# Optimization experiments

Hardware: AMD Instinct MI355X
Metric: run time of the kernel (lower is better)

Reference implementation:

```python
import jax, jax.numpy as jnp
from jax import lax

D_MODEL = 1024
BATCH = 1
SEQ = 16384
DEPTH = 1
DEC_BATCH = 16
DEC_SEQ = 32
PAST_LEN = 1024

CHUNK = 64
Q_BLOCK = 128

A_HEADS = 8
A_HEAD_DIM = 64
D_A = A_HEADS * A_HEAD_DIM
DECAY_LORA = 64
AAA_LORA = 64
GATE_LORA = 128
A_COLS = 3 * D_A + DECAY_LORA + AAA_LORA + GATE_LORA
A_SPLITS = (D_A, 2 * D_A, 3 * D_A, 3 * D_A + DECAY_LORA, 3 * D_A + DECAY_LORA + AAA_LORA)
LNX_EPS = A_HEAD_DIM * 1e-5

B_HEADS = 8
Q_LORA = 256
KV_LORA = 128
NOPE_DIM = 64
ROPE_DIM = 32
V_DIM = 64
D_B = B_HEADS * V_DIM
B_COLS = Q_LORA + KV_LORA + ROPE_DIM
ROPE_BASE = 10000.0
ATTN_SCALE = (NOPE_DIM + ROPE_DIM) ** -0.5
RMS_EPS = 1e-6

GATE_COLS = 2 * D_MODEL
N_IN = A_COLS + B_COLS + GATE_COLS

D_FF = -(-8 * D_MODEL // (3 * 256)) * 256
LN_EPS = 1e-5
DN_ALPHA = (2 * DEPTH) ** 0.25
DN_BETA = (8 * DEPTH) ** -0.25


def layer_norm(x, g, b):
    xf = x.astype(jnp.float32)
    mu = jnp.mean(xf, -1, keepdims=True)
    var = jnp.mean(jnp.square(xf - mu), -1, keepdims=True)
    return ((xf - mu) * lax.rsqrt(var + LN_EPS)).astype(x.dtype) * g + b


def rms_norm(x, g):
    xf = x.astype(jnp.float32)
    return (xf * lax.rsqrt(jnp.mean(xf * xf, -1, keepdims=True) + RMS_EPS)).astype(x.dtype) * g


def apply_rope(x, pos):
    half = ROPE_DIM // 2
    inv = ROPE_BASE ** (-jnp.arange(half, dtype=jnp.float32) / half)
    ang = pos.astype(jnp.float32)[:, None] * inv
    shape = (ang.shape[0],) + (1,) * (x.ndim - 3) + (half,)
    cos, sin = jnp.cos(ang).reshape(shape), jnp.sin(ang).reshape(shape)
    x1 = x[..., :half].astype(jnp.float32)
    x2 = x[..., half:].astype(jnp.float32)
    return jnp.concatenate([x1 * cos - x2 * sin, x1 * sin + x2 * cos], -1).astype(x.dtype)


def in_projection(x, w_in):
    p = x @ w_in
    return p[..., :A_COLS], p[..., A_COLS:A_COLS + B_COLS], p[..., A_COLS + B_COLS:]


def wkv_scan(r, w, k, v, aa, bb, s0):
    def step(S, inp):
        r_t, w_t, k_t, v_t, a_t, b_t = inp
        sa = jnp.einsum('bhvk,bhk->bhv', S, a_t)
        S = S * w_t[:, :, None, :] + sa[..., None] * b_t[:, :, None, :] + v_t[..., None] * k_t[:, :, None, :]
        return S, jnp.einsum('bhvk,bhk->bhv', S, r_t)
    xs = tuple(jnp.moveaxis(t, 1, 0) for t in (r, w, k, v, aa, bb))
    s_last, y = lax.scan(step, s0, xs)
    return s_last, jnp.moveaxis(y, 0, 1)


def rwkv_branch(p_a, shift_prev, wkv_prev, mu_shift, w0, w_w2, a0, w_a2, w_g2, k_k, k_a, r_k, lnx_g, lnx_b):
    B, T, _ = p_a.shape
    f32 = jnp.float32
    prev = jnp.concatenate([shift_prev.astype(p_a.dtype), p_a[:, :-1]], axis=1)
    xs = p_a + (prev - p_a) * mu_shift
    r, k, v, wd, ad, gd = jnp.split(xs, A_SPLITS, axis=-1)
    logw = -jax.nn.softplus(-(w0 + jnp.tanh(wd) @ w_w2).astype(f32)) - 0.5
    decay = jnp.exp(-jnp.exp(logw))
    a = jax.nn.sigmoid((a0 + ad @ w_a2).astype(f32))
    g = jax.nn.sigmoid(gd) @ w_g2
    heads = lambda t: t.astype(f32).reshape(B, T, A_HEADS, A_HEAD_DIM)
    kk = heads(k * k_k)
    kk = kk / jnp.maximum(jnp.linalg.norm(kk, axis=-1, keepdims=True), 1e-12)
    a_h = heads(a)
    k_h = heads(k.astype(f32) * (1.0 + (a - 1.0) * k_a.astype(f32)))
    r_h, v_h = heads(r), heads(v)
    s_last, y = wkv_scan(r_h, heads(decay), k_h, v_h, -kk, kk * a_h, wkv_prev.astype(f32))
    mu = jnp.mean(y, -1, keepdims=True)
    var = jnp.mean(jnp.square(y - mu), -1, keepdims=True)
    yn = ((y - mu) * lax.rsqrt(var + LNX_EPS)).reshape(B, T, D_A).astype(p_a.dtype) * lnx_g + lnx_b
    bonus = (jnp.sum(r_h * k_h * r_k.astype(f32), -1, keepdims=True) * v_h).reshape(B, T, D_A)
    out = (yn + bonus.astype(p_a.dtype)) * g
    return out, p_a[:, -1:], s_last.astype(wkv_prev.dtype)


def mla_project(p_b, pos, q_norm_g, w_uq, kv_norm_g):
    B, T, _ = p_b.shape
    cq = rms_norm(p_b[..., :Q_LORA], q_norm_g)
    ckv = rms_norm(p_b[..., Q_LORA:Q_LORA + KV_LORA], kv_norm_g)
    kpe = apply_rope(p_b[..., Q_LORA + KV_LORA:], pos)
    q = (cq @ w_uq).reshape(B, T, B_HEADS, NOPE_DIM + ROPE_DIM)
    return q[..., :NOPE_DIM], apply_rope(q[..., NOPE_DIM:], pos), ckv, kpe


def mla_expand(ckv, w_ukv):
    B, S, _ = ckv.shape
    kv = (ckv @ w_ukv).reshape(B, S, B_HEADS, NOPE_DIM + V_DIM)
    return kv[..., :NOPE_DIM], kv[..., NOPE_DIM:]


def attend(q_nope, q_pe, k_nope, k_pe, v, allowed):
    s = jnp.einsum('bqhd,bkhd->bhqk', q_nope, k_nope) + jnp.einsum('bqhr,bkr->bhqk', q_pe, k_pe)
    s = s.astype(jnp.float32) * ATTN_SCALE
    if allowed is not None:
        s = jnp.where(allowed, s, -jnp.inf)
    p = jax.nn.softmax(s, axis=-1).astype(v.dtype)
    return jnp.einsum('bhqk,bkhd->bqhd', p, v)


def mla_prompt_attention(q_nope, q_pe, k_nope, k_pe, v):
    B, S = q_nope.shape[:2]
    nb = S // Q_BLOCK
    blocks = lambda t: jnp.moveaxis(t.reshape((B, nb, Q_BLOCK) + t.shape[2:]), 1, 0)
    key_chunk = jnp.arange(S) // CHUNK

    def one_block(args):
        i, qn, qp = args
        q_chunk = (i * Q_BLOCK + jnp.arange(Q_BLOCK)) // CHUNK
        allowed = key_chunk[None, :] <= q_chunk[:, None]
        return attend(qn, qp, k_nope, k_pe, v, allowed)

    out = lax.map(one_block, (jnp.arange(nb), blocks(q_nope), blocks(q_pe)))
    return jnp.moveaxis(out, 0, 1).reshape(B, S, D_B)


def merge_and_channel_mix(x, y_a, y_b, g_cols, b_gate, w_o, ln1_g, ln1_b, w_gu, w_down, ln2_g, ln2_b):
    gates = jax.nn.sigmoid(g_cols + b_gate)
    m = gates[..., :D_MODEL] * y_a + gates[..., D_MODEL:] * y_b
    h = layer_norm(DN_ALPHA * x + m @ w_o, ln1_g, ln1_b)
    gu = h @ w_gu
    f = (jax.nn.silu(gu[..., :D_FF]) * gu[..., D_FF:]) @ w_down
    return layer_norm(DN_ALPHA * h + f, ln2_g, ln2_b)


def setup_inputs(seed: int = 0) -> dict:
    key = jax.random.key(seed)
    ks = iter(jax.random.split(key, 48))
    nrm = lambda shape, scale: jax.random.normal(next(ks), shape, jnp.float32) * scale
    return {
        "x_prompt": nrm((BATCH, SEQ, D_MODEL), 1.0),
        "x_sample": nrm((DEC_BATCH, DEC_SEQ, D_MODEL), 1.0),
        "cache_ckv": nrm((DEC_BATCH, PAST_LEN, KV_LORA), 1.0),
        "cache_kpe": nrm((DEC_BATCH, PAST_LEN, ROPE_DIM), 1.0),
        "state_wkv": nrm((DEC_BATCH, A_HEADS, A_HEAD_DIM, A_HEAD_DIM), 0.5),
        "state_shift": nrm((DEC_BATCH, 1, A_COLS), 1.0),
        "w_in": nrm((D_MODEL, N_IN), D_MODEL ** -0.5),
        "mu_shift": jax.random.uniform(next(ks), (A_COLS,), jnp.float32),
        "w0": nrm((D_A,), 0.5) - 0.5,
        "w_w2": nrm((DECAY_LORA, D_A), 0.1 * DECAY_LORA ** -0.5),
        "a0": nrm((D_A,), 0.5),
        "w_a2": nrm((AAA_LORA, D_A), 0.1 * AAA_LORA ** -0.5),
        "w_g2": nrm((GATE_LORA, D_A), GATE_LORA ** -0.5),
        "k_k": 0.85 + nrm((D_A,), 0.05),
        "k_a": 1.0 + nrm((D_A,), 0.05),
        "r_k": nrm((A_HEADS, A_HEAD_DIM), 0.1),
        "lnx_g": 1.0 + nrm((D_A,), 0.05),
        "lnx_b": nrm((D_A,), 0.02),
        "w_pa": nrm((D_A, D_MODEL), D_A ** -0.5),
        "q_norm_g": 1.0 + nrm((Q_LORA,), 0.05),
        "w_uq": nrm((Q_LORA, B_HEADS * (NOPE_DIM + ROPE_DIM)), Q_LORA ** -0.5),
        "kv_norm_g": 1.0 + nrm((KV_LORA,), 0.05),
        "w_ukv": nrm((KV_LORA, B_HEADS * (NOPE_DIM + V_DIM)), KV_LORA ** -0.5),
        "w_pb": nrm((D_B, D_MODEL), D_B ** -0.5),
        "b_gate": nrm((GATE_COLS,), 0.01),
        "w_o": nrm((D_MODEL, D_MODEL), DN_BETA * D_MODEL ** -0.5),
        "ln1_g": 1.0 + nrm((D_MODEL,), 0.05),
        "ln1_b": nrm((D_MODEL,), 0.02),
        "w_gu": nrm((D_MODEL, 2 * D_FF), D_MODEL ** -0.5),
        "w_down": nrm((D_FF, D_MODEL), DN_BETA * D_FF ** -0.5),
        "ln2_g": 1.0 + nrm((D_MODEL,), 0.05),
        "ln2_b": nrm((D_MODEL,), 0.02),
    }


def reference(x_prompt, x_sample, cache_ckv, cache_kpe, state_wkv, state_shift,
              w_in, mu_shift, w0, w_w2, a0, w_a2, w_g2, k_k, k_a, r_k, lnx_g, lnx_b, w_pa,
              q_norm_g, w_uq, kv_norm_g, w_ukv, w_pb,
              b_gate, w_o, ln1_g, ln1_b, w_gu, w_down, ln2_g, ln2_b):
    rwkv_w = (mu_shift, w0, w_w2, a0, w_a2, w_g2, k_k, k_a, r_k, lnx_g, lnx_b)
    tail_w = (b_gate, w_o, ln1_g, ln1_b, w_gu, w_down, ln2_g, ln2_b)

    y_prompt = x_prompt
    ckv_p = kpe_p = wkv_p = shift_p = None
    for _ in range(DEPTH):
        Bp, Tp, _ = y_prompt.shape
        pa, pb, pg = in_projection(y_prompt, w_in)
        shift0 = jnp.zeros((Bp, 1, A_COLS), y_prompt.dtype)
        wkv0 = jnp.zeros((Bp, A_HEADS, A_HEAD_DIM, A_HEAD_DIM), y_prompt.dtype)
        ya_p, shift_p, wkv_p = rwkv_branch(pa, shift0, wkv0, *rwkv_w)
        pos_p = jnp.arange(Tp)
        qn, qp, ckv_p, kpe_p = mla_project(pb, pos_p, q_norm_g, w_uq, kv_norm_g)
        kn, vv = mla_expand(ckv_p, w_ukv)
        yb_p = mla_prompt_attention(qn, qp, kn, kpe_p, vv)
        y_prompt = merge_and_channel_mix(y_prompt, ya_p @ w_pa, yb_p @ w_pb, pg, *tail_w)

    y_sample = x_sample
    ckv_s = kpe_s = wkv_s = shift_s = None
    for _ in range(DEPTH):
        Bs, Ts, _ = y_sample.shape
        pa, pb, pg = in_projection(y_sample, w_in)
        ya_s, shift_s, wkv_s = rwkv_branch(pa, state_shift, state_wkv, *rwkv_w)
        pos_s = PAST_LEN + jnp.arange(Ts)
        qn, qp, ckv_s, kpe_s = mla_project(pb, pos_s, q_norm_g, w_uq, kv_norm_g)
        ckv_all = jnp.concatenate([cache_ckv.astype(ckv_s.dtype), ckv_s], axis=1)
        kpe_all = jnp.concatenate([cache_kpe.astype(kpe_s.dtype), kpe_s], axis=1)
        kn, vv = mla_expand(ckv_all, w_ukv)
        yb_s = attend(qn, qp, kn, kpe_all, vv, None).reshape(Bs, Ts, D_B)
        y_sample = merge_and_channel_mix(y_sample, ya_s @ w_pa, yb_s @ w_pb, pg, *tail_w)

    return (y_prompt, y_sample, ckv_p, kpe_p, wkv_p, shift_p, ckv_s, kpe_s, wkv_s, shift_s)
```

## Files before the change

### kernel.hip

```cpp
#include <hip/hip_runtime.h>
#include <hip/hip_cooperative_groups.h>
#include <cstdio>
#include <cstdint>
namespace cg = cooperative_groups;


#ifndef PROBE_DUP
#define PROBE_DUP -1
#endif
#ifndef MULTI_LAUNCH
#define MULTI_LAUNCH 0
#endif

#define DI __device__ __forceinline__
typedef unsigned short bf16_t;
typedef short bf16x8 __attribute__((ext_vector_type(8)));
typedef short s16x4 __attribute__((ext_vector_type(4)));
typedef float f32x16 __attribute__((ext_vector_type(16)));
typedef float f32x4 __attribute__((ext_vector_type(4)));
typedef float f32x2 __attribute__((ext_vector_type(2)));
typedef unsigned u32x4 __attribute__((ext_vector_type(4)));
typedef unsigned u32x2 __attribute__((ext_vector_type(2)));
typedef __bf16 bf2_t __attribute__((ext_vector_type(2)));

// ... 559 lines not shown
      }
      if (lane < 16) {
        const float o1 = k1[q] * rc[q] - k2[q] * rs_[q], o2 = k1[q] * rs_[q] + k2[q] * rc[q];
        float* dst = (t < NP) ? p.out + F_KPEP + (size_t)t * 32 : p.out + F_KPES + (size_t)(t - NP) * 32;
        dst[lane] = o1; dst[16 + lane] = o2;
        bf16_t* kp = (bf16_t*)(ws + O_KPEB) + (size_t)slot_of_token(t) * 32;
        kp[lane] = f2bf(o1); kp[16 + lane] = f2bf(o2);
      }
    }
  }
  __syncthreads();
  const int w = wave, cb = 64 * w;
  {
    int r = (tidx() & 31);
    f32x16 acc[3];
    mm32<3, 16>(lds + L2_CQ, 528, (const bf16_t*)(ws + O_WUQ) + (size_t)(96 * w) * 256, 256, lane, acc);
    bf16_t* Q = (bf16_t*)((unsigned char*)p.out + OO_Q);
    const int j = r & 15;
#pragma unroll
    for (int i = 0; i < 16; ++i) {
      const int t = t0 + crow(i, h);
      const float own = acc[2][i], oth = __shfl_xor(own, 16);
      const float c = rope[t * 32 + j], sn = rope[t * 32 + 16 + j];
      acc[2][i] = (r < 16) ? own * c - oth * sn : oth * sn + own * c;
    }
    stage_store16<3>(lds + L2B_STG + w * (32 * 208), lane, Q + (size_t)t0 * 768 + 96 * w, 768, [&](int nt, int i) { return f2bf(acc[nt][i] * QSCALE); });
  }
  __syncthreads();
  kv_expand(p, lds, w, lane, slot_of_token(t0));
  __syncthreads();
}

DI void p2_cache_tile(const Params& p, unsigned char* lds, int ctile) {
  const int tid = tidx(), wave = __builtin_amdgcn_readfirstlane(tid >> 6), lane = tid & 63;
  const int b = ctile >> 5, j0 = (ctile & 31) * 32;
  {
    const int row = tid >> 4, c = (tid & 15) * 8;
    const float* src = p.in[2] + ((size_t)(b * PAST + j0 + row)) * 128 + c;
    f32x4 a = *(const f32x4*)src, d = *(const f32x4*)(src + 4);
    float f[8] = {a[0], a[1], a[2], a[3], d[0], d[1], d[2], d[3]};
    *(u32x4*)(lds + L2_CKV + row * 272 + c * 2) = pack8(f);
  }
  __syncthreads();
  kv_expand(p, lds, wave, lane, NP + b * SKV + j0);
  __syncthreads();
}

DI void phase2(const Params& p, unsigned char* lds) {
  constexpr int NTT = NT / 32, NCT = DB * PAST / 32;
  {
    bf16_t* vT = (bf16_t*)((unsigned char*)p.out + OO_VT);
    for (int id = blockIdx.x * NTHREADS + tidx(); id < 8 * 64 * 64; id += gridDim.x * NTHREADS) vT[(size_t)(id >> 6) * NKVP + NKV + (id & 63)] = 0;
  }
  unsigned* ctr2 = (unsigned*)(p.ws + O_CTR) + 16;
  volatile int* s_itemp = (volatile int*)(lds + LDS_CTRL);
  for (;;) {
    if (tidx() == 0) *s_itemp = (int)atomicAdd(ctr2, 1u);
    __syncthreads();
    const int item = *s_itemp;
    __syncthreads();
    if (item >= 2 * NTT + NCT) break;
    if (item < NTT) p2_token_tile_b(p, lds, item);
    else if (item < 2 * NTT) p2_token_tile_a(p, lds, item - NTT);
    else p2_cache_tile(p, lds, item - 2 * NTT);
  }
}

constexpr int AT_KSTRIDE = 208, AT_VSTRIDE = 136, AT_KBYTES = 64 * AT_KSTRIDE, AT_STAGE = AT_KBYTES + 64 * AT_VSTRIDE;

DI void attn_item(const Params& p, unsigned char* lds, int hd, int qtok0, int nact, int slot0, int ntiles, int nvalid, bool causal) {
  const int tid = tidx(), wave = __builtin_amdgcn_readfirstlane(tid >> 6), lane = tid & 63, r = lane & 31, h = lane >> 5;
  const bf16_t* Q = (const bf16_t*)((const unsigned char*)p.out + OO_Q);
  const bf16_t* knb = (const bf16_t*)(p.ws + O_KNB) + (size_t)hd * NKVP * 64;
  const bf16_t* kpeb = (const bf16_t*)(p.ws + O_KPEB);
  const bf16_t* vT = (const bf16_t*)((const unsigned char*)p.out + OO_VT) + (size_t)hd * 64 * NKVP;
  bf16_t* YB = (bf16_t*)(p.ws + O_YB);
  const bool active = wave < nact;
  const int qtok = qtok0 + 32 * wave;
  const int wlim = !active ? 0 : (causal ? (qtok >> 6) + 1 : ntiles);
  bf16x8 qf[6];
  if (active) {
#pragma unroll
    for (int ks = 0; ks < 6; ++ks) qf[ks] = *(const bf16x8*)(Q + (size_t)(qtok + r) * 768 + 96 * hd + ks * 16 + h * 8);
  } else {
#pragma unroll
    for (int ks = 0; ks < 6; ++ks) qf[ks] = (bf16x8){0, 0, 0, 0, 0, 0, 0, 0};
  }
  f32x16 o0, o1;
#pragma unroll
  for (int i = 0; i < 16; ++i) { o0[i] = 0.f; o1[i] = 0.f; }
  float mrun = 0.f, lsum = 0.f;
  const int k_key = tid >> 3, k_ch = tid & 7;
  const int pe_key = (tid & 255) >> 2, pe_ch = tid & 3;
  const int v_dim = tid >> 3, v_ch = tid & 7;
  u32x4 rk, rpe, rv;
  auto gload = [&](int kt) {
    const int s = slot0 + kt * 64;
    rk = *(const u32x4*)(knb + (size_t)(s + k_key) * 64 + k_ch * 8);
    if (tid < 256) rpe = *(const u32x4*)(kpeb + (size_t)(s + pe_key) * 32 + pe_ch * 8);
    rv = *(const u32x4*)(vT + (size_t)v_dim * NKVP + s + v_ch * 8);
  };
  auto lstore = [&](int buf) {
    unsigned char* b = lds + buf * AT_STAGE;
    *(u32x4*)(b + k_key * AT_KSTRIDE + k_ch * 16) = rk;
    if (tid < 256) *(u32x4*)(b + pe_key * AT_KSTRIDE + 128 + pe_ch * 16) = rpe;
    u32x2 lo = {rv[0], rv[1]}, hi = {rv[2], rv[3]};
    *(u32x2*)(b + AT_KBYTES + v_dim * AT_VSTRIDE + v_ch * 16) = lo;
    *(u32x2*)(b + AT_KBYTES + v_dim * AT_VSTRIDE + v_ch * 16 + 8) = hi;
  };
  gload(0); lstore(0);
  __syncthreads();
  for (int kt = 0; kt < ntiles; ++kt) {
    const bool more = kt + 1 < ntiles;
    if (more) gload(kt + 1);
    if (kt < wlim) {
      const unsigned char* kb = lds + (kt & 1) * AT_STAGE;
      const unsigned char* vb = kb + AT_KBYTES;
      f32x16 s0, s1;
      const float nm = -mrun;
#pragma unroll
      for (int i = 0; i < 16; ++i) { s0[i] = nm; s1[i] = nm; }
#pragma unroll
      for (int ks = 0; ks < 6; ++ks) {
        const bf16x8 a0 = *(const bf16x8*)(kb + r * AT_KSTRIDE + ks * 32 + h * 16);
        const bf16x8 a1 = *(const bf16x8*)(kb + (32 + r) * AT_KSTRIDE + ks * 32 + h * 16);
        s0 = MFMA32(a0, qf[ks], s0);
        s1 = MFMA32(a1, qf[ks], s1);
      }
      if (kt * 64 + 64 > nvalid) {
#pragma unroll
        for (int i = 0; i < 16; ++i) {
          const int key = kt * 64 + crow(i, h);
          if (key >= nvalid) s0[i] = -1e30f;
          if (key + 32 >= nvalid) s1[i] = -1e30f;
        }
      }
      float mx = s0[0];
#pragma unroll
      for (int i = 1; i < 16; ++i) mx = fmaxf(mx, s0[i]);
#pragma unroll
      for (int i = 0; i < 16; ++i) mx = fmaxf(mx, s1[i]);
      mx = fmaxf(mx, __shfl_xor(mx, 32));
      const bool far = fabsf(mx) > 20.f && mx > -1e29f;
      if (__builtin_amdgcn_ballot_w64(far) != 0ull) {
        const float delta = far ? mx : 0.f;
        const float alpha = __builtin_amdgcn_exp2f(-delta);
        mrun += delta; lsum *= alpha;
#pragma unroll
        for (int i = 0; i < 16; ++i) { o0[i] *= alpha; o1[i] *= alpha; s0[i] -= delta; s1[i] -= delta; }
      }
      float rs = 0.f;
#pragma unroll
      for (int i = 0; i < 16; ++i) { s0[i] = __builtin_amdgcn_exp2f(s0[i]); rs += s0[i]; }
#pragma unroll
      for (int i = 0; i < 16; ++i) { s1[i] = __builtin_amdgcn_exp2f(s1[i]); rs += s1[i]; }
      lsum += rs;
#pragma unroll
      for (int mt = 0; mt < 2; ++mt)
#pragma unroll
        for (int s = 0; s < 2; ++s) {
          const f32x16& sv = mt ? s1 : s0;
          u32x4 pw;
          pw[0] = pk2(sv[8 * s], sv[8 * s + 1]); pw[1] = pk2(sv[8 * s + 2], sv[8 * s + 3]);
          pw[2] = pk2(sv[8 * s + 4], sv[8 * s + 5]); pw[3] = pk2(sv[8 * s + 6], sv[8 * s + 7]);
          const bf16x8 pb = __builtin_bit_cast(bf16x8, pw);
          const int kbase = mt * 32 + 16 * s + 4 * h;
          {
            const s16x4 lo = *(const s16x4*)(vb + r * AT_VSTRIDE + kbase * 2);
            const s16x4 hi = *(const s16x4*)(vb + r * AT_VSTRIDE + (kbase + 8) * 2);
            const bf16x8 av = __builtin_shufflevector(lo, hi, 0, 1, 2, 3, 4, 5, 6, 7);
            o0 = MFMA32(av, pb, o0);
          }
          {
            const s16x4 lo = *(const s16x4*)(vb + (32 + r) * AT_VSTRIDE + kbase * 2);
            const s16x4 hi = *(const s16x4*)(vb + (32 + r) * AT_VSTRIDE + (kbase + 8) * 2);
            const bf16x8 av = __builtin_shufflevector(lo, hi, 0, 1, 2, 3, 4, 5, 6, 7);
            o1 = MFMA32(av, pb, o1);
          }
        }
    }
    if (more) lstore((kt + 1) & 1);
    __syncthreads();
  }
  if (active) {
    const float lt = lsum + __shfl_xor(lsum, 32);
    const float inv = 1.f / lt;
    bf16_t* dst = YB + (size_t)(qtok + r) * 512 + hd * 64;
#pragma unroll
    for (int g = 0; g < 4; ++g) {
      u32x2 a, b;
      a[0] = pk2(o0[4 * g] * inv, o0[4 * g + 1] * inv); a[1] = pk2(o0[4 * g + 2] * inv, o0[4 * g + 3] * inv);
      b[0] = pk2(o1[4 * g] * inv, o1[4 * g + 1] * inv); b[1] = pk2(o1[4 * g + 2] * inv, o1[4 * g + 3] * inv);
      *(u32x2*)(dst + 8 * g + 4 * h) = a;
      *(u32x2*)(dst + 32 + 8 * g + 4 * h) = b;
    }
  }
}

constexpr int SC_TOK = 32, SC_ARR = SC_TOK * 64 * 4, SC_STAGE = 6 * SC_ARR;
static_assert(2 * SC_STAGE <= LDS_CTRL, "lds scan");
DI float dpp_sum8(float x) {
  x += __builtin_bit_cast(float, __builtin_amdgcn_update_dpp(0, __builtin_bit_cast(int, x), 0xB1, 0xF, 0xF, true));
  x += __builtin_bit_cast(float, __builtin_amdgcn_update_dpp(0, __builtin_bit_cast(int, x), 0x4E, 0xF, 0xF, true));
  x += __builtin_bit_cast(float, __builtin_amdgcn_update_dpp(0, __builtin_bit_cast(int, x), 0x141, 0xF, 0xF, true));
  return x;
}
DI float hsum4(f32x4 x) { return (x[0] + x[2]) + (x[1] + x[3]); }
template <bool DUAL>
DI void scan_job(const Params& p, unsigned char* lds, int head, int tok0, int nsteps, const float* init  ,
                 bf16_t* Y  , float* state_out  , bf16_t* Y2 = nullptr, float* state2 = nullptr) {
  const int tid = tidx(), wave = __builtin_amdgcn_readfirstlane(tid >> 6), lane = tid & 63;
  const bf16_t* SR = (const bf16_t*)(p.ws + O_SIN);
  const bf16_t* SK = SR + (size_t)NT * 512; const bf16_t* SV = SK + (size_t)NT * 512; const bf16_t* SA = SV + (size_t)NT * 512; const bf16_t* SB = SA + (size_t)NT * 512;
  const _Float16* SW = (const _Float16*)(SB + (size_t)NT * 512);
  u32x4 rg[3];
  auto gload = [&](int c) {
    const int tb = tok0 + c * SC_TOK;
#pragma unroll
    for (int i = 0; i < 3; ++i) {
      const int L = tid + NTHREADS * i, arr = L >> 8, tok = (L & 255) >> 3, ch = L & 7;
      const bf16_t* base = arr == 0 ? SA : arr == 1 ? SB : arr == 2 ? (const bf16_t*)SW : arr == 3 ? SK : arr == 4 ? SR : SV;
      rg[i] = *(const u32x4*)(base + (size_t)(tb + tok) * 512 + head * 64 + ch * 8);
    }
  };
  auto lstore = [&](int buf) {
    unsigned char* b = lds + buf * SC_STAGE;
#pragma unroll
    for (int i = 0; i < 3; ++i) {
      const int L = tid + NTHREADS * i, arr = L >> 8, tok = (L & 255) >> 3, ch = L & 7;
      float f[8];
      if (arr == 2) {
#pragma unroll
        for (int j = 0; j < 4; ++j) {
          const unsigned u = rg[i][j];
          f[2 * j] = (float)__builtin_bit_cast(_Float16, (unsigned short)(u & 0xffffu));
          f[2 * j + 1] = (float)__builtin_bit_cast(_Float16, (unsigned short)(u >> 16));
        }
      } else unpack8(rg[i], f);
      float* d = (float*)(b + arr * SC_ARR + tok * 256 + ch * 32);
      *(f32x4*)d = (f32x4){f[0], f[1], f[2], f[3]};
      *(f32x4*)(d + 4) = (f32x4){f[4], f[5], f[6], f[7]};
    }
  };
  const int rl = lane >> 3, c = lane & 7;
  const int vrow = 8 * wave + rl;
  f32x4 sl = {0.f, 0.f, 0.f, 0.f}, sh = {0.f, 0.f, 0.f, 0.f};
  if (init) { sl = *(const f32x4*)(init + vrow * 64 + 8 * c); sh = *(const f32x4*)(init + vrow * 64 + 8 * c + 4); }
  f32x4 tl, th;
#pragma unroll
  for (int j = 0; j < 4; ++j) { tl[j] = (8 * c + j == vrow) ? 1.f : 0.f; th[j] = (8 * c + 4 + j == vrow) ? 1.f : 0.f; }
  gload(0); lstore(0);
  __syncthreads();
  const int nch = nsteps / SC_TOK;
  for (int ci = 0; ci < nch; ++ci) {
    const bool more = ci + 1 < nch;
    if (more) gload(ci + 1);
    {
      const unsigned char* b = lds + (ci & 1) * SC_STAGE + c * 32;
      const unsigned char* bv = lds + (ci & 1) * SC_STAGE + 5 * SC_ARR + vrow * 4;
      bf16_t* yp = Y + (size_t)(tok0 + ci * SC_TOK + c) * 512 + head * 64 + vrow;
      bf16_t* yp2 = DUAL ? Y2 + (size_t)(tok0 + ci * SC_TOK + c) * 512 + head * 64 + vrow : nullptr;
      f32x4 AL[2], AH[2], BL[2], BH[2], WL[2], WH[2], KL[2], KH[2], RL[2], RH[2]; float V1[2];
#define SC_LOAD(slot, t)                                                                                                        \
      { AL[slot] = *(const f32x4*)(b + 0 * SC_ARR + (t) * 256); AH[slot] = *(const f32x4*)(b + 0 * SC_ARR + (t) * 256 + 16);    \
        BL[slot] = *(const f32x4*)(b + 1 * SC_ARR + (t) * 256); BH[slot] = *(const f32x4*)(b + 1 * SC_ARR + (t) * 256 + 16);    \
        WL[slot] = *(const f32x4*)(b + 2 * SC_ARR + (t) * 256); WH[slot] = *(const f32x4*)(b + 2 * SC_ARR + (t) * 256 + 16);    \
        KL[slot] = *(const f32x4*)(b + 3 * SC_ARR + (t) * 256); KH[slot] = *(const f32x4*)(b + 3 * SC_ARR + (t) * 256 + 16);    \
        RL[slot] = *(const f32x4*)(b + 4 * SC_ARR + (t) * 256); RH[slot] = *(const f32x4*)(b + 4 * SC_ARR + (t) * 256 + 16);    \
        V1[slot] = *(const float*)(bv + (t) * 256); }
      SC_LOAD(0, 0)
      float ysel = 0.f, ysel2 = 0.f;
#pragma unroll
      for (int t = 0; t < SC_TOK; ++t) {
        if (t + 1 < SC_TOK) SC_LOAD((t + 1) & 1, t + 1)
        const f32x4 al = AL[t & 1], ah = AH[t & 1], bl = BL[t & 1], bh = BH[t & 1], wl = WL[t & 1], wh = WH[t & 1], kl = KL[t & 1], kh = KH[t & 1], rlo = RL[t & 1], rhi = RH[t & 1];
        const float vv = V1[t & 1];
        {
          const float sa = dpp_sum8(hsum4(sl * al + sh * ah));
          sl = sl * wl + (sa * bl + vv * kl);
          sh = sh * wh + (sa * bh + vv * kh);
          const float y = dpp_sum8(hsum4(sl * rlo + sh * rhi));
          ysel = (c == (t & 7)) ? y : ysel;
          if ((t & 7) == 7) yp[(size_t)(t - 7) * 512] = f2bf(ysel);
        }
        if (DUAL) {
          const float sa = dpp_sum8(hsum4(tl * al + th * ah));
          tl = tl * wl + sa * bl;
          th = th * wh + sa * bh;
          const float y = dpp_sum8(hsum4(tl * rlo + th * rhi));
          ysel2 = (c == (t & 7)) ? y : ysel2;
          if ((t & 7) == 7) yp2[(size_t)(t - 7) * 512] = f2bf(ysel2);
        }
      }
#undef SC_LOAD
    }
    if (more) lstore((ci + 1) & 1);
    __syncthreads();
  }
  *(f32x4*)(state_out + vrow * 64 + 8 * c) = sl;
  *(f32x4*)(state_out + vrow * 64 + 8 * c + 4) = sh;
  if (DUAL) { *(f32x4*)(state2 + vrow * 64 + 8 * c) = tl; *(f32x4*)(state2 + vrow * 64 + 8 * c + 4) = th; }
}

constexpr int Q_PSCAN = 8 * SCC, Q_PATT = 512, Q_SATT = 128, Q_SSCAN = 128, Q_TOTAL = Q_PSCAN + Q_PATT + Q_SATT + Q_SSCAN;
DI void phase3(const Params& p, unsigned char* lds) {
  volatile int* s_itemp = (volatile int*)(lds + LDS_CTRL);
  unsigned* ctr = (unsigned*)(p.ws + O_CTR);
  float* Gb = (float*)((unsigned char*)p.out + OO_GH);
  float* Hb = Gb + (size_t)8 * SCC * 4096;
  bf16_t* Y = (bf16_t*)(p.ws + O_Y);
  bf16_t* E = (bf16_t*)(p.ws + O_E);
  for (;;) {
    if (tidx() == 0) *s_itemp = (int)atomicAdd(ctr, 1u);
    __syncthreads();
    const int item = *s_itemp;
    __syncthreads();
    if (item >= Q_TOTAL) break;
    if (item < Q_PSCAN) {
      const int hd = item / SCC, c = item % SCC;
      if (c == 0) scan_job<false>(p, lds, hd, 0, SCL, nullptr, Y, Hb + ((size_t)hd * SCC) * 4096);
      else scan_job<true>(p, lds, hd, c * SCL, SCL, nullptr, Y, Hb + ((size_t)hd * SCC + c) * 4096, E, Gb + ((size_t)hd * SCC + c) * 4096);
    } else if (item < Q_PSCAN + Q_PATT) {
      const int k = item - Q_PSCAN, qb = 63 - (k >> 3), hd = k & 7;
      attn_item(p, lds, hd, qb * 256, 8, 0, qb * 4 + 4, (qb * 4 + 4) * 64, true);
    } else if (item < Q_PSCAN + Q_PATT + Q_SATT) {
      const int k = item - Q_PSCAN - Q_PATT, b = k >> 3, hd = k & 7;
      attn_item(p, lds, hd, NP + b * 32, 1, NP + b * SKV, 17, SKV, false);
    } else {
      const int k = item - Q_PSCAN - Q_PATT - Q_SATT, b = k >> 3, hd = k & 7;
      scan_job<false>(p, lds, hd, NP + b * 32, 32, p.in[4] + ((size_t)b * 8 + hd) * 4096, Y, p.out + F_WKVS + ((size_t)b * 8 + hd) * 4096);
    }
  }
}

DI void phase3b(const Params& p, unsigned char* lds) {
  if (blockIdx.x >= 32) return;
  const int hd = blockIdx.x & 7, q = blockIdx.x >> 3, tid = tidx();
  const float* Gb = (const float*)((unsigned char*)p.out + OO_GH);
  const float* Hb = Gb + (size_t)8 * SCC * 4096;
  bf16_t* SST = (bf16_t*)((unsigned char*)p.out + OO_SST);
  float* S = (float*)lds;
  float* Gs = S + 16 * 65 + 3;
  Gs = (float*)lds + 1044;
  const int vl = tid >> 5, v = 16 * q + vl, k0 = (tid & 31) * 2;
  f32x2 cur = *(const f32x2*)(Hb + ((size_t)hd * SCC) * 4096 + v * 64 + k0);
  for (int c = 1; c < SCC; ++c) {
    const float* Gc = Gb + ((size_t)hd * SCC + c) * 4096;
    const f32x4 ga = *(const f32x4*)(Gc + tid * 8), gb2 = *(const f32x4*)(Gc + tid * 8 + 4);
    f32x2 o = *(const f32x2*)(Hb + ((size_t)hd * SCC + c) * 4096 + v * 64 + k0);
    __syncthreads();
    S[vl * 65 + k0] = cur[0]; S[vl * 65 + k0 + 1] = cur[1];
    *(f32x4*)(Gs + tid * 8) = ga; *(f32x4*)(Gs + tid * 8 + 4) = gb2;
    *(unsigned*)(SST + ((size_t)c * 8 + hd) * 4096 + v * 64 + k0) = pk2(cur[0], cur[1]);
    __syncthreads();
#pragma unroll 8
    for (int i = 0; i < 64; ++i) {
      const float sv = S[vl * 65 + i];
      const f32x2 g = *(const f32x2*)(Gs + i * 64 + k0);
      o[0] += sv * g[0]; o[1] += sv * g[1];
    }
    cur = o;
  }
  *(f32x2*)(p.out + F_WKVP + (size_t)hd * 4096 + v * 64 + k0) = cur;
}

DI void phase4a(const Params& p) {
  const int tid = tidx(), lane = tid & 63, r = lane & 31, hh = lane >> 5;
  const int gw = (blockIdx.x * NTHREADS + tid) >> 6, ngw = (gridDim.x * NTHREADS) >> 6;
  const bf16_t* Y = (const bf16_t*)(p.ws + O_Y);
  const bf16_t* E = (const bf16_t*)(p.ws + O_E);
  const bf16_t* SST = (const bf16_t*)((unsigned char*)p.out + OO_SST);
  const bf16_t* SV = (const bf16_t*)(p.ws + O_SIN) + 2 * (size_t)NT * 512;
  const bf16_t* G = (const bf16_t*)(p.ws + O_G);
  const float* RK = (const float*)(p.ws + O_RK);
  bf16_t* YA = (bf16_t*)(p.ws + O_YA);
  for (int task = gw; task < (NT / 32) * 8; task += ngw) {
    const int tile = task >> 3, hd = task & 7, t0 = tile * 32, t = t0 + r;
    f32x16 acc[2];
#pragma unroll
    for (int i = 0; i < 16; ++i) { acc[0][i] = 0.f; acc[1][i] = 0.f; }
    const int c = t0 < NP ? t0 / SCL : 0;
    if (c >= 1) {
      const bf16_t* sst = SST + ((size_t)c * 8 + hd) * 4096;
#pragma unroll
      for (int ks = 0; ks < 4; ++ks) {
        const bf16x8 bv = *(const bf16x8*)(E + (size_t)t * 512 + hd * 64 + ks * 16 + hh * 8);
#pragma unroll
        for (int mt = 0; mt < 2; ++mt) {
          const bf16x8 av = *(const bf16x8*)(sst + (mt * 32 + r) * 64 + ks * 16 + hh * 8);
          acc[mt] = MFMA32(av, bv, acc[mt]);
        }
      }
    }
    float sum = 0.f;
#pragma unroll
    for (int mt = 0; mt < 2; ++mt)
#pragma unroll
      for (int g = 0; g < 4; ++g) {
        const u32x2 yv = *(const u32x2*)(Y + (size_t)t * 512 + hd * 64 + mt * 32 + 8 * g + 4 * hh);
        acc[mt][4 * g] += __uint_as_float(yv[0] << 16); acc[mt][4 * g + 1] += __uint_as_float(yv[0] & 0xffff0000u);
        acc[mt][4 * g + 2] += __uint_as_float(yv[1] << 16); acc[mt][4 * g + 3] += __uint_as_float(yv[1] & 0xffff0000u);
        sum += (acc[mt][4 * g] + acc[mt][4 * g + 1]) + (acc[mt][4 * g + 2] + acc[mt][4 * g + 3]);
      }
    sum += __shfl_xor(sum, 32);
    const float mean = sum * (1.f / 64.f);
    float sq = 0.f;
#pragma unroll
    for (int mt = 0; mt < 2; ++mt)
#pragma unroll
      for (int i = 0; i < 16; ++i) { const float d = acc[mt][i] - mean; sq += d * d; }
    sq += __shfl_xor(sq, 32);
    const float rstd = rsqrtf(sq * (1.f / 64.f) + 64e-5f);
    const float bon = RK[(size_t)t * 8 + hd];
#pragma unroll
    for (int mt = 0; mt < 2; ++mt)
#pragma unroll
      for (int g = 0; g < 4; ++g) {
        const int c0 = hd * 64 + mt * 32 + 8 * g + 4 * hh;
        const size_t o = (size_t)t * 512 + c0;
        const f32x4 lg = *(const f32x4*)(p.in[16] + c0), lb = *(const f32x4*)(p.in[17] + c0);
        const u32x2 vv = *(const u32x2*)(SV + o), gg = *(const u32x2*)(G + o);
        const float vf[4] = {__uint_as_float(vv[0] << 16), __uint_as_float(vv[0] & 0xffff0000u), __uint_as_float(vv[1] << 16), __uint_as_float(vv[1] & 0xffff0000u)};
        const float gf[4] = {__uint_as_float(gg[0] << 16), __uint_as_float(gg[0] & 0xffff0000u), __uint_as_float(gg[1] << 16), __uint_as_float(gg[1] & 0xffff0000u)};
        float ov[4];
#pragma unroll
        for (int j = 0; j < 4; ++j) ov[j] = ((acc[mt][4 * g + j] - mean) * rstd * lg[j] + lb[j] + bon * vf[j]) * gf[j];
        u32x2 w; w[0] = pk2(ov[0], ov[1]); w[1] = pk2(ov[2], ov[3]);
        *(u32x2*)(YA + o) = w;
      }
  }
  conv_x(p, (bf16_t*)((unsigned char*)p.out + OO_XB), blockIdx.x * NTHREADS + tidx(), gridDim.x * NTHREADS);
}

DI bool small_tile_of_block(int& m0, int& n0) {
  const int j = blockIdx.x >> 3;
  if (gridDim.x != 256 || (blockIdx.x & 7) != (j & 7)) return false;
  m0 = NP + (j >> 3) * 128; n0 = (j & 7) * 128; return true;
}
template <int TM>
DI void p4_tile(const Params& p, unsigned char* lds, int m0, int n0) {
  const bf16_t* XB = (const bf16_t*)((unsigned char*)p.out + OO_XB);
  const bf16_t* WIN = (const bf16_t*)(p.ws + O_WIN);
  const bf16_t* YA = (const bf16_t*)(p.ws + O_YA);
  const bf16_t* YB = (const bf16_t*)(p.ws + O_YB);
  bf16_t* M = (bf16_t*)(p.ws + O_M);
  const int tid = tidx(), lane = tid & 63, h = lane >> 5, wn = __builtin_amdgcn_readfirstlane(tid >> 6) >> 2;
  f32x16 accg[TM][2], accv[TM][2];
  gemm_mainloop<TM, 2>(YB, 512, (const bf16_t*)(p.ws + O_WPB), 512, 512, m0, n0, 1024, accv, lds);
  gemm_mainloop<TM, 2>(XB, DM, WIN + (size_t)(PABC + 1024) * DM, DM, DM, m0, n0, 1024, accg, lds);
#pragma unroll
  for (int tn = 0; tn < 2; ++tn)
#pragma unroll
    for (int g = 0; g < 4; ++g) {
      const f32x4 bg = *(const f32x4*)(p.in[24] + 1024 + n0 + wn * 64 + tn * 32 + 8 * g + 4 * h);
#pragma unroll
      for (int tm = 0; tm < TM; ++tm)
#pragma unroll
        for (int j = 0; j < 4; ++j) accv[tm][tn][4 * g + j] *= sigmoidf_(accg[tm][tn][4 * g + j] + bg[j]);
      __builtin_amdgcn_sched_barrier(0);
    }
  gemm_mainloop<TM, 2>(XB, DM, WIN + (size_t)PABC * DM, DM, DM, m0, n0, 1024, accg, lds);
#pragma unroll
  for (int tn = 0; tn < 2; ++tn)
#pragma unroll
    for (int g = 0; g < 4; ++g) {
      const f32x4 bg = *(const f32x4*)(p.in[24] + n0 + wn * 64 + tn * 32 + 8 * g + 4 * h);
#pragma unroll
      for (int tm = 0; tm < TM; ++tm)
#pragma unroll
        for (int j = 0; j < 4; ++j) {
          const float e = __expf(-(accg[tm][tn][4 * g + j] + bg[j]));
          accv[tm][tn][4 * g + j] *= (1.f + e);
          accg[tm][tn][4 * g + j] = 1.f / (1.f + e);
        }
      __builtin_amdgcn_sched_barrier(0);
    }
  gemm_mainloop<TM, 2, false>(YA, 512, (const bf16_t*)(p.ws + O_WPA), 512, 512, m0, n0, 1024, accv, lds);
  epilogue_bf16<TM, 2, 128>(accv, lds, M, DM, m0, n0, DM, [&](int tm, int tn, int g, int, int) { return acc4(accg[tm][tn], g) * acc4(accv[tm][tn], g); });
}
DI void phase4(const Params& p, unsigned char* lds) {
  if (gridDim.x == 256) {
    TileIter ti; ti.init(NP / 256, 8);
    int tmi, tni;
    while (ti.next(tmi, tni)) p4_tile<2>(p, lds, tmi * 256, tni * 128);
    int m0, n0;
    if (small_tile_of_block(m0, n0)) p4_tile<1>(p, lds, m0, n0);
  } else {
    TileIter ti; ti.init(NT / 128, 8);
    int tmi, tni;
    while (ti.next(tmi, tni)) p4_tile<1>(p, lds, tmi * 128, tni * 128);
  }
}

template <int TM, int TN, int NST>
DI void p5_tile(const Params& p, unsigned char* lds, int m0, int n0) {
  const bf16_t* M = (const bf16_t*)(p.ws + O_M);
  bf16_t* Z = (bf16_t*)(p.ws + O_Z);
  f32x16 acc[TM][TN];
  gemm_mainloop<TM, TN, true, NST>(M, DM, (const bf16_t*)(p.ws + O_WO), DM, DM, m0, n0, 1024, acc, lds);
  epilogue_bf16<TM, TN, 64 * TN>(acc, lds, Z, DM, m0, n0, DM, [&](int tm, int tn, int g, int rowl, int coll) {
    const f32x4 xv = *(const f32x4*)(xrow(p, m0 + rowl) + n0 + coll);
    return xv * DN_ALPHA + acc4(acc[tm][tn], g);
  });
}
DI void phase5(const Params& p, unsigned char* lds) {
  if (gridDim.x == 256) {
    TileIter ti; ti.init(NP / 256, 4);
    int tmi, tni;
    while (ti.next(tmi, tni)) p5_tile<2, 4, 2>(p, lds, tmi * 256, tni * 256);
    int m0, n0;
    if (small_tile_of_block(m0, n0)) p5_tile<1, 2, 3>(p, lds, m0, n0);
  } else {
    TileIter ti; ti.init(NT / 256, 8);
    int tmi, tni;
    while (ti.next(tmi, tni)) p5_tile<2, 2, 3>(p, lds, tmi * 256, tni * 128);
  }
}
template <bool OUT_BF16>
DI void ln_rows(const bf16_t* src, const float* g, const float* b, bf16_t* dst16, float* dst32) {
  const int gw = (blockIdx.x * NTHREADS + tidx()) >> 6, ngw = (gridDim.x * NTHREADS) >> 6, lane = tidx() & 63;
  for (int t = gw; t < NT; t += ngw) {
    const u32x4* xr = (const u32x4*)(src + (size_t)t * DM) + lane;
    float v[16]; float s = 0.f;
#pragma unroll
    for (int j = 0; j < 2; ++j) { unpack8(xr[64 * j], v + 8 * j); }
#pragma unroll
    for (int j = 0; j < 16; ++j) s += v[j];
    const float mean = wave_sum(s) * (1.f / DM);
    float s2 = 0.f;
#pragma unroll
    for (int j = 0; j < 16; ++j) { v[j] -= mean; s2 += v[j] * v[j]; }
    const float rstd = rsqrtf(wave_sum(s2) * (1.f / DM) + 1e-5f);
#pragma unroll
    for (int j = 0; j < 2; ++j) {
      const int c = 8 * lane + 512 * j;
      const f32x4 g0 = *(const f32x4*)(g + c), g1 = *(const f32x4*)(g + c + 4), b0 = *(const f32x4*)(b + c), b1 = *(const f32x4*)(b + c + 4);
      float o[8];
#pragma unroll
      for (int q = 0; q < 4; ++q) { o[q] = v[8 * j + q] * rstd * g0[q] + b0[q]; o[4 + q] = v[8 * j + 4 + q] * rstd * g1[q] + b1[q]; }
      if (OUT_BF16) *(u32x4*)(dst16 + (size_t)t * DM + c) = pack8(o);
      else { *(f32x4*)(dst32 + (size_t)t * DM + c) = (f32x4){o[0], o[1], o[2], o[3]}; *(f32x4*)(dst32 + (size_t)t * DM + c + 4) = (f32x4){o[4], o[5], o[6], o[7]}; }
    }
  }
}

DI void phase6(const Params& p, unsigned char* lds) {
  const bf16_t* H = (const bf16_t*)(p.ws + O_H);
  bf16_t* ACT = (bf16_t*)(p.ws + O_ACT);
  constexpr int NMT = NT / 256, NNT = 5632 / 256;
  TileIter ti; ti.init(NMT, NNT);
  int tmi, tni;
  while (ti.next(tmi, tni)) {
    const int m0 = tmi * 256, n0 = tni * 256;
    f32x16 acc[2][4];
    gemm_mainloop<2, 4, true, 2>(H, DM, (const bf16_t*)(p.ws + O_WGU), DM, DM, m0, n0, 5632, acc, lds);
    epilogue_bf16<2, 4, 128>(acc, lds, ACT, DFF, m0, tni * 128, DFF, [&](int tm, int q, int g, int, int) {
      f32x4 o;
#pragma unroll
      for (int j = 0; j < 4; ++j) { const float gte = acc[tm][2 * q][4 * g + j], up = acc[tm][2 * q + 1][4 * g + j]; o[j] = gte * sigmoidf_(gte) * up; }
      return o;
    });
  }
}
template <int TM, int TN, int NST>
DI void p7_tile(const Params& p, unsigned char* lds, int m0, int n0) {
  const bf16_t* H = (const bf16_t*)(p.ws + O_H);
  const bf16_t* ACT = (const bf16_t*)(p.ws + O_ACT);
  bf16_t* Z2 = (bf16_t*)(p.ws + O_Z2);
  f32x16 acc[TM][TN];
  gemm_mainloop<TM, TN, true, NST>(ACT, DFF, (const bf16_t*)(p.ws + O_WDN), DFF, DFF, m0, n0, 1024, acc, lds);
  epilogue_bf16<TM, TN, 64 * TN>(acc, lds, Z2, DM, m0, n0, DM, [&](int tm, int tn, int g, int rowl, int coll) {
    const u32x2 hv = *(const u32x2*)(H + (size_t)(m0 + rowl) * DM + n0 + coll);
    const f32x4 hf = {__uint_as_float(hv[0] << 16), __uint_as_float(hv[0] & 0xffff0000u), __uint_as_float(hv[1] << 16), __uint_as_float(hv[1] & 0xffff0000u)};
    return hf * DN_ALPHA + acc4(acc[tm][tn], g);
  });
}
DI void phase7(const Params& p, unsigned char* lds) {
  if (gridDim.x == 256) {
    TileIter ti; ti.init(NP / 256, 4);
    int tmi, tni;
    while (ti.next(tmi, tni)) p7_tile<2, 4, 2>(p, lds, tmi * 256, tni * 256);
    int m0, n0;
    if (small_tile_of_block(m0, n0)) p7_tile<1, 2, 3>(p, lds, m0, n0);
  } else {
    TileIter ti; ti.init(NT / 256, 8);
    int tmi, tni;
    while (ti.next(tmi, tni)) p7_tile<2, 2, 3>(p, lds, tmi * 256, tni * 128);
  }
}

DI void run_phase(const Params& p, unsigned char* lds, int ph) {
  switch (ph) {
    case 0: phase0(p, lds); break;
    case 1: phase1(p, lds); break;
    case 2: phase2(p, lds); break;
    case 3: phase3(p, lds); break;
    case 4: phase4a(p); break;
    case 5: phase4(p, lds); break;
    case 6: phase5(p, lds); break;
    case 7: ln_rows<true>((const bf16_t*)(p.ws + O_Z), p.in[26], p.in[27], (bf16_t*)(p.ws + O_H), nullptr); break;
    case 8: phase6(p, lds); break;
    case 9: phase7(p, lds); break;
    case 11: phase3b(p, lds); break;
    case 10: ln_rows<false>((const bf16_t*)(p.ws + O_Z2), p.in[30], p.in[31], nullptr, p.out + F_Y); break;
  }
}
constexpr int NPHASES = 11;

DI unsigned ctl_ld(unsigned* p) { return __hip_atomic_load(p, __ATOMIC_RELAXED, __HIP_MEMORY_SCOPE_AGENT); }
DI unsigned ctl_add(unsigned* p, unsigned v) { return __hip_atomic_fetch_add(p, v, __ATOMIC_RELAXED, __HIP_MEMORY_SCOPE_AGENT); }
DI void xbar(unsigned* ctl, unsigned x, unsigned nloc, unsigned nx, unsigned k) {
  asm volatile("s_waitcnt vmcnt(0)" ::: "memory");
  __syncthreads();
  if (threadIdx.x == 0) {
    const unsigned old = ctl_add(&ctl[(24 + x) * 64], 1u);
    if (old + 1u == k * nloc) {
      __builtin_amdgcn_fence(__ATOMIC_RELEASE, "agent");
      asm volatile("s_waitcnt vmcnt(0)" ::: "memory");
      ctl_add(&ctl[40 * 64], 1u);
    }
    while (ctl_ld(&ctl[40 * 64]) < k * nx) __builtin_amdgcn_s_sleep(1);
    __builtin_amdgcn_fence(__ATOMIC_ACQUIRE, "agent");
    asm volatile("s_waitcnt vmcnt(0)" ::: "memory");
  }
  __syncthreads();
}

__global__ void __launch_bounds__(NTHREADS) mega_kernel(Params p) {
  extern __shared__ __attribute__((aligned(16))) unsigned char lds[];
  volatile unsigned* s_bar = (volatile unsigned*)(lds + LDS_CTRL + 16);
  cg::grid_group grid = cg::this_grid();
  unsigned* ctl = (unsigned*)(p.ws + O_CTR);
  const unsigned x = (unsigned)__builtin_amdgcn_s_getreg((3 << 11) | 20) & 0xFu;
  if (threadIdx.x == 0) ctl_add(&ctl[(8 + x) * 64], 1u);
  run_phase(p, lds, 0); grid.sync();
  if (threadIdx.x == 0) {
    unsigned nx = 0;
    for (int i = 0; i < 16; ++i) nx += ctl_ld(&ctl[(8 + i) * 64]) != 0u ? 1u : 0u;
    s_bar[0] = ctl_ld(&ctl[(8 + x) * 64]); s_bar[1] = nx;
  }
  __syncthreads();
  const unsigned nloc = __builtin_amdgcn_readfirstlane(s_bar[0]), nx = __builtin_amdgcn_readfirstlane(s_bar[1]);
  run_phase(p, lds, 1); xbar(ctl, x, nloc, nx, 1);
  run_phase(p, lds, 2); xbar(ctl, x, nloc, nx, 2);
  run_phase(p, lds, 3); xbar(ctl, x, nloc, nx, 3);
  run_phase(p, lds, 11); xbar(ctl, x, nloc, nx, 4);
  run_phase(p, lds, 4); xbar(ctl, x, nloc, nx, 5);
  run_phase(p, lds, 5); xbar(ctl, x, nloc, nx, 6);
  run_phase(p, lds, 6); xbar(ctl, x, nloc, nx, 7);
  run_phase(p, lds, 7); xbar(ctl, x, nloc, nx, 8);
  run_phase(p, lds, 8); xbar(ctl, x, nloc, nx, 9);
  run_phase(p, lds, 9); xbar(ctl, x, nloc, nx, 10);
  run_phase(p, lds, 10);
}
template <int PH> __global__ void __launch_bounds__(NTHREADS) phase_kernel(Params p) {
  extern __shared__ __attribute__((aligned(16))) unsigned char lds[];
  run_phase(p, lds, PH);
}
template <int PH> static void launch_phase(const Params& p, int grid, hipStream_t stream) {
  (void)hipFuncSetAttribute((const void*)phase_kernel<PH>, hipFuncAttributeMaxDynamicSharedMemorySize, LDS_BYTES);
  hipLaunchKernelGGL(phase_kernel<PH>, dim3(grid), dim3(NTHREADS), LDS_BYTES, stream, p);
}

extern "C" void kernel_launch(void* const* d_in, const int* in_sizes, int n_in, void* d_out, int out_size, void* d_ws, size_t ws_size, hipStream_t stream) {
  static int grid_blocks = 0;
  if (grid_blocks == 0) {
    if (n_in != 32 || ws_size < WS_END) { fprintf(stderr, "kernel_launch: unexpected n_in %d or ws_size %zu (< %zu)\n", n_in, ws_size, (size_t)WS_END); grid_blocks = -1; return; }
    int dev = 0, cus = 0, per_cu = 0;
    (void)hipGetDevice(&dev);
    (void)hipDeviceGetAttribute(&cus, hipDeviceAttributeMultiprocessorCount, dev);
#if MULTI_LAUNCH
    per_cu = 1;
#else
    (void)hipFuncSetAttribute((const void*)mega_kernel, hipFuncAttributeMaxDynamicSharedMemorySize, LDS_BYTES);
    (void)hipOccupancyMaxActiveBlocksPerMultiprocessor(&per_cu, (const void*)mega_kernel, NTHREADS, LDS_BYTES);
#endif
    if (per_cu < 1) { fprintf(stderr, "kernel_launch: occupancy query gave %d\n", per_cu); grid_blocks = -1; return; }
    grid_blocks = cus;
  }
  if (grid_blocks < 0) return;
  Params p{};
  for (int i = 0; i < 32; ++i) p.in[i] = (const float*)d_in[i];
  p.out = (float*)d_out;
  p.ws = (unsigned char*)d_ws;
#if MULTI_LAUNCH
  launch_phase<0>(p, grid_blocks, stream); launch_phase<1>(p, grid_blocks, stream); launch_phase<2>(p, grid_blocks, stream); launch_phase<3>(p, grid_blocks, stream); launch_phase<11>(p, grid_blocks, stream);
  launch_phase<4>(p, grid_blocks, stream); launch_phase<5>(p, grid_blocks, stream); launch_phase<6>(p, grid_blocks, stream); launch_phase<7>(p, grid_blocks, stream);
  launch_phase<8>(p, grid_blocks, stream); launch_phase<9>(p, grid_blocks, stream); launch_phase<10>(p, grid_blocks, stream);
#else
  (void)hipMemsetAsync((unsigned char*)d_ws + O_CTR, 0, 16384, stream);
  void* args[] = {&p};
  hipError_t e = hipLaunchCooperativeKernel((void*)mega_kernel, dim3(grid_blocks), dim3(NTHREADS), args, LDS_BYTES, stream);
  if (e != hipSuccess) fprintf(stderr, "cooperative launch failed: %s (grid %d)\n", hipGetErrorString(e), grid_blocks);
#endif
}
```

Measured before the change: 1.636 ms.

## Fold chunk-state chain pass into phase-3 work queue with completion counter

The separate phase that chains per-chunk RWKV states (previously run by 32 blocks after a grid-wide barrier) becomes 32 work items in the phase-3 dynamic queue. The items are queued after the prompt attention items and spin on a counter that each prompt scan job increments on completion. This removes one grid barrier and lets the sequential chain overlap with the remaining attention and sample-scan work. In exchange it adds spin-waiting blocks and relies on correct release/acquire fencing around the counter.

```diff
diff --git a/kernel.hip b/kernel.hip
--- a/kernel.hip
+++ b/kernel.hip
@@ -885,40 +885,8 @@
   if (DUAL) { *(f32x4*)(state2 + vrow * 64 + 8 * c) = tl; *(f32x4*)(state2 + vrow * 64 + 8 * c + 4) = th; }
 }
 
-constexpr int Q_PSCAN = 8 * SCC, Q_PATT = 512, Q_SATT = 128, Q_SSCAN = 128, Q_TOTAL = Q_PSCAN + Q_PATT + Q_SATT + Q_SSCAN;
-DI void phase3(const Params& p, unsigned char* lds) {
-  volatile int* s_itemp = (volatile int*)(lds + LDS_CTRL);
-  unsigned* ctr = (unsigned*)(p.ws + O_CTR);
-  float* Gb = (float*)((unsigned char*)p.out + OO_GH);
-  float* Hb = Gb + (size_t)8 * SCC * 4096;
-  bf16_t* Y = (bf16_t*)(p.ws + O_Y);
-  bf16_t* E = (bf16_t*)(p.ws + O_E);
-  for (;;) {
-    if (tidx() == 0) *s_itemp = (int)atomicAdd(ctr, 1u);
-    __syncthreads();
-    const int item = *s_itemp;
-    __syncthreads();
-    if (item >= Q_TOTAL) break;
-    if (item < Q_PSCAN) {
-      const int hd = item / SCC, c = item % SCC;
-      if (c == 0) scan_job<false>(p, lds, hd, 0, SCL, nullptr, Y, Hb + ((size_t)hd * SCC) * 4096);
-      else scan_job<true>(p, lds, hd, c * SCL, SCL, nullptr, Y, Hb + ((size_t)hd * SCC + c) * 4096, E, Gb + ((size_t)hd * SCC + c) * 4096);
-    } else if (item < Q_PSCAN + Q_PATT) {
-      const int k = item - Q_PSCAN, qb = 63 - (k >> 3), hd = k & 7;
-      attn_item(p, lds, hd, qb * 256, 8, 0, qb * 4 + 4, (qb * 4 + 4) * 64, true);
-    } else if (item < Q_PSCAN + Q_PATT + Q_SATT) {
-      const int k = item - Q_PSCAN - Q_PATT, b = k >> 3, hd = k & 7;
-      attn_item(p, lds, hd, NP + b * 32, 1, NP + b * SKV, 17, SKV, false);
-    } else {
-      const int k = item - Q_PSCAN - Q_PATT - Q_SATT, b = k >> 3, hd = k & 7;
-      scan_job<false>(p, lds, hd, NP + b * 32, 32, p.in[4] + ((size_t)b * 8 + hd) * 4096, Y, p.out + F_WKVS + ((size_t)b * 8 + hd) * 4096);
-    }
-  }
-}
-
-DI void phase3b(const Params& p, unsigned char* lds) {
-  if (blockIdx.x >= 32) return;
-  const int hd = blockIdx.x & 7, q = blockIdx.x >> 3, tid = tidx();
+DI void chain_item(const Params& p, unsigned char* lds, int hd, int q) {
+  const int tid = tidx();
   const float* Gb = (const float*)((unsigned char*)p.out + OO_GH);
   const float* Hb = Gb + (size_t)8 * SCC * 4096;
   bf16_t* SST = (bf16_t*)((unsigned char*)p.out + OO_SST);
@@ -947,6 +915,54 @@
   *(f32x2*)(p.out + F_WKVP + (size_t)hd * 4096 + v * 64 + k0) = cur;
 }
 
+constexpr int Q_PSCAN = 8 * SCC, Q_PATT = 512, Q_CHAIN = 32, Q_SATT = 128, Q_SSCAN = 128, Q_TOTAL = Q_PSCAN + Q_PATT + Q_CHAIN + Q_SATT + Q_SSCAN;
+DI void phase3(const Params& p, unsigned char* lds) {
+  volatile int* s_itemp = (volatile int*)(lds + LDS_CTRL);
+  unsigned* ctr = (unsigned*)(p.ws + O_CTR);
+  unsigned* sdone = ctr + 32;
+  float* Gb = (float*)((unsigned char*)p.out + OO_GH);
+  float* Hb = Gb + (size_t)8 * SCC * 4096;
+  bf16_t* Y = (bf16_t*)(p.ws + O_Y);
+  bf16_t* E = (bf16_t*)(p.ws + O_E);
+  for (;;) {
+    if (tidx() == 0) *s_itemp = (int)atomicAdd(ctr, 1u);
+    __syncthreads();
+    const int item = *s_itemp;
+    __syncthreads();
+    if (item >= Q_TOTAL) break;
+    if (item < Q_PSCAN) {
+      const int hd = item / SCC, c = item % SCC;
+      if (c == 0) scan_job<false>(p, lds, hd, 0, SCL, nullptr, Y, Hb + ((size_t)hd * SCC) * 4096);
+      else scan_job<true>(p, lds, hd, c * SCL, SCL, nullptr, Y, Hb + ((size_t)hd * SCC + c) * 4096, E, Gb + ((size_t)hd * SCC + c) * 4096);
+      asm volatile("s_waitcnt vmcnt(0)" ::: "memory");
+      __syncthreads();
+      if (threadIdx.x == 0) {
+        __builtin_amdgcn_fence(__ATOMIC_RELEASE, "agent");
+        asm volatile("s_waitcnt vmcnt(0)" ::: "memory");
+        __hip_atomic_fetch_add(sdone, 1u, __ATOMIC_RELAXED, __HIP_MEMORY_SCOPE_AGENT);
+      }
+    } else if (item < Q_PSCAN + Q_PATT) {
+      const int k = item - Q_PSCAN, qb = 63 - (k >> 3), hd = k & 7;
+      attn_item(p, lds, hd, qb * 256, 8, 0, qb * 4 + 4, (qb * 4 + 4) * 64, true);
+    } else if (item < Q_PSCAN + Q_PATT + Q_CHAIN) {
+      const int k = item - Q_PSCAN - Q_PATT;
+      if (threadIdx.x == 0) {
+        while (__hip_atomic_load(sdone, __ATOMIC_RELAXED, __HIP_MEMORY_SCOPE_AGENT) < (unsigned)Q_PSCAN) __builtin_amdgcn_s_sleep(4);
+        __builtin_amdgcn_fence(__ATOMIC_ACQUIRE, "agent");
+        asm volatile("s_waitcnt vmcnt(0)" ::: "memory");
+      }
+      __syncthreads();
+      chain_item(p, lds, k & 7, k >> 3);
+    } else if (item < Q_PSCAN + Q_PATT + Q_CHAIN + Q_SATT) {
+      const int k = item - Q_PSCAN - Q_PATT - Q_CHAIN, b = k >> 3, hd = k & 7;
+      attn_item(p, lds, hd, NP + b * 32, 1, NP + b * SKV, 17, SKV, false);
+    } else {
+      const int k = item - Q_PSCAN - Q_PATT - Q_CHAIN - Q_SATT, b = k >> 3, hd = k & 7;
+      scan_job<false>(p, lds, hd, NP + b * 32, 32, p.in[4] + ((size_t)b * 8 + hd) * 4096, Y, p.out + F_WKVS + ((size_t)b * 8 + hd) * 4096);
+    }
+  }
+}
+
 DI void phase4a(const Params& p) {
   const int tid = tidx(), lane = tid & 63, r = lane & 31, hh = lane >> 5;
   const int gw = (blockIdx.x * NTHREADS + tid) >> 6, ngw = (gridDim.x * NTHREADS) >> 6;
@@ -1184,7 +1200,6 @@
     case 7: ln_rows<true>((const bf16_t*)(p.ws + O_Z), p.in[26], p.in[27], (bf16_t*)(p.ws + O_H), nullptr); break;
     case 8: phase6(p, lds); break;
     case 9: phase7(p, lds); break;
-    case 11: phase3b(p, lds); break;
     case 10: ln_rows<false>((const bf16_t*)(p.ws + O_Z2), p.in[30], p.in[31], nullptr, p.out + F_Y); break;
   }
 }
@@ -1227,13 +1242,12 @@
   run_phase(p, lds, 1); xbar(ctl, x, nloc, nx, 1);
   run_phase(p, lds, 2); xbar(ctl, x, nloc, nx, 2);
   run_phase(p, lds, 3); xbar(ctl, x, nloc, nx, 3);
-  run_phase(p, lds, 11); xbar(ctl, x, nloc, nx, 4);
-  run_phase(p, lds, 4); xbar(ctl, x, nloc, nx, 5);
-  run_phase(p, lds, 5); xbar(ctl, x, nloc, nx, 6);
-  run_phase(p, lds, 6); xbar(ctl, x, nloc, nx, 7);
-  run_phase(p, lds, 7); xbar(ctl, x, nloc, nx, 8);
-  run_phase(p, lds, 8); xbar(ctl, x, nloc, nx, 9);
-  run_phase(p, lds, 9); xbar(ctl, x, nloc, nx, 10);
+  run_phase(p, lds, 4); xbar(ctl, x, nloc, nx, 4);
+  run_phase(p, lds, 5); xbar(ctl, x, nloc, nx, 5);
+  run_phase(p, lds, 6); xbar(ctl, x, nloc, nx, 6);
+  run_phase(p, lds, 7); xbar(ctl, x, nloc, nx, 7);
+  run_phase(p, lds, 8); xbar(ctl, x, nloc, nx, 8);
+  run_phase(p, lds, 9); xbar(ctl, x, nloc, nx, 9);
   run_phase(p, lds, 10);
 }
 template <int PH> __global__ void __launch_bounds__(NTHREADS) phase_kernel(Params p) {
@@ -1267,7 +1281,7 @@
   p.out = (float*)d_out;
   p.ws = (unsigned char*)d_ws;
 #if MULTI_LAUNCH
-  launch_phase<0>(p, grid_blocks, stream); launch_phase<1>(p, grid_blocks, stream); launch_phase<2>(p, grid_blocks, stream); launch_phase<3>(p, grid_blocks, stream); launch_phase<11>(p, grid_blocks, stream);
+  launch_phase<0>(p, grid_blocks, stream); launch_phase<1>(p, grid_blocks, stream); launch_phase<2>(p, grid_blocks, stream); launch_phase<3>(p, grid_blocks, stream);
   launch_phase<4>(p, grid_blocks, stream); launch_phase<5>(p, grid_blocks, stream); launch_phase<6>(p, grid_blocks, stream); launch_phase<7>(p, grid_blocks, stream);
   launch_phase<8>(p, grid_blocks, stream); launch_phase<9>(p, grid_blocks, stream); launch_phase<10>(p, grid_blocks, stream);
 #else
```

Result: no change. 1.611 ms (-1.5%).
